# Kernel optimization log

Hardware: AMD Instinct MI355X
Metric: run time of the kernel (lower is better)

Reference implementation:

```python
import math
import functools
import jax
import jax.numpy as jnp
from jax import lax
import numpy as np

D_MODEL = 4096
BATCH = 4
SEQ = 2048
DEPTH = 2
DEC_BATCH = 8
DEC_SEQ = 4
PAST_LEN = 16384
PAGE_SIZE = 128

D_MIX = D_MODEL
W_A = D_MIX // 4
A_GROUP = 128
A_HEADS = W_A // A_GROUP
A_CHUNK = 128
W_B = D_MIX // 2
DN_HEAD = 128
DN_HEADS = W_B // DN_HEAD
CONV_K = 4
DN_CONV_DIM = 3 * W_B
DN_CHUNK = 64
W_C = D_MIX - W_A - W_B
C_HEAD = 128
C_HEADS = W_C // C_HEAD
C_KV_HEADS = 2
C_GROUPS = C_HEADS // C_KV_HEADS
C_KV = C_KV_HEADS * C_HEAD
IDX_HEADS = 16
IDX_DIM = 64
TOPK_MAX = 256
Q_BLOCK = 128
EPS = 1e-6

IN_SPLITS = (W_A, W_A, W_A,
             DN_CONV_DIM, W_B, DN_HEADS, DN_HEADS,
             W_C, C_KV, C_KV, W_C,
             IDX_HEADS * IDX_DIM, IDX_DIM, IDX_HEADS)
D_IN = sum(IN_SPLITS)


def _rmsnorm(x, g):
    xf = x.astype(jnp.float32)
    y = xf * lax.rsqrt(jnp.mean(xf * xf, axis=-1, keepdims=True) + EPS)
    return (y * g.astype(jnp.float32)).astype(x.dtype)


def _layernorm(x, g):
    xf = x.astype(jnp.float32)
    mu = jnp.mean(xf, axis=-1, keepdims=True)
    d = xf - mu
    y = d * lax.rsqrt(jnp.mean(d * d, axis=-1, keepdims=True) + EPS)
    return (y * g.astype(jnp.float32)).astype(x.dtype)


def _l2norm(x):
    xf = x.astype(jnp.float32)
    return (xf * lax.rsqrt(jnp.sum(xf * xf, axis=-1, keepdims=True) + EPS)).astype(x.dtype)


def _split_in(p):
    points = np.cumsum(np.array(IN_SPLITS))[:-1].tolist()
    return jnp.split(p, points, axis=-1)


def _gather_rows(x, idx):
    return jax.vmap(lambda xb, ib: xb[ib])(x, idx)


def _causal_conv(x, prev, w):
    L = x.shape[1]
    xp = jnp.concatenate([prev, x], axis=1)
    y = xp[:, 0:L] * w[0]
    for j in range(1, CONV_K):
        y = y + xp[:, j:j + L] * w[j]
    return jax.nn.silu(y), xp[:, -(CONV_K - 1):]


def _chunk_mlp(u, v, w_s, b_s):
    B, L, _ = u.shape
    C = min(A_CHUNK, L)
    n = L // C
    vr = v.reshape(B, n, C, A_HEADS, A_GROUP)
    wm = jnp.where(jnp.tril(jnp.ones((C, C), bool)), w_s[:, :C, :C], 0.0)
    mixed = jnp.einsum('hts,bnshd->bnthd', wm, vr) + b_s[:, :C].T[None, None, :, :, None]
    return u * mixed.reshape(B, L, W_A)


def _gated_delta(q, k, v, g, beta, s0):
    out_dtype = v.dtype
    B, L, H, DK = q.shape
    DV = v.shape[-1]
    C = math.gcd(L, DN_CHUNK)
    n = L // C
    f = jnp.float32

    def chunks(t):
        t = t.astype(f).reshape((B, n, C, H) + t.shape[3:])
        return jnp.moveaxis(t, (1, 3), (0, 2))

    qc = chunks(q) * DK ** -0.5
    kc, vc, gc, bc = chunks(k), chunks(v), chunks(g), chunks(beta)
    G = jnp.cumsum(gc, axis=-1)
    incl = jnp.tril(jnp.ones((C, C), bool))
    strict = jnp.tril(jnp.ones((C, C), bool), -1)
    diff = G[..., :, None] - G[..., None, :]
    decay = jnp.where(incl, jnp.exp(jnp.where(incl, diff, 0.0)), 0.0)
    kb = kc * bc[..., None]
    a = jnp.where(strict, jnp.einsum('nbhcd,nbhsd->nbhcs', kb, kc) * decay, 0.0)
    eye = jnp.broadcast_to(jnp.eye(C, dtype=f), a.shape)
    rhs = jnp.concatenate([vc * bc[..., None], kb * jnp.exp(G)[..., None]], axis=-1)
    sol = lax.linalg.triangular_solve(eye + a, rhs, left_side=True, lower=True, unit_diagonal=True)
    uc, wc = sol[..., :DV], sol[..., DV:]
    attn = jnp.where(incl, jnp.einsum('nbhcd,nbhsd->nbhcs', qc, kc) * decay, 0.0)
    qg = qc * jnp.exp(G)[..., None]
    kg = kc * jnp.exp(G[..., -1:] - G)[..., None]
    gl = jnp.exp(G[..., -1])

    def step(s, xs):
        qg_i, kg_i, u_i, w_i, attn_i, gl_i = xs
        v_new = u_i - jnp.einsum('bhcd,bhde->bhce', w_i, s)
        o = jnp.einsum('bhcd,bhde->bhce', qg_i, s) + jnp.einsum('bhcs,bhse->bhce', attn_i, v_new)
        s = s * gl_i[..., None, None] + jnp.einsum('bhcd,bhce->bhde', kg_i, v_new)
        return s, o

    s_fin, o = lax.scan(step, s0.astype(f), (qg, kg, uc, wc, attn, gl))
    o = jnp.swapaxes(jnp.moveaxis(o, 0, 1), 2, 3).reshape(B, L, H, DV)
    return o.astype(out_dtype), s_fin.astype(s0.dtype)


def _indexer_topk(q_idx, w_idx, q_pos, k_idx, top_k):
    n_keys = k_idx.shape[1]
    logits = jnp.einsum('bthd,bld->bthl', q_idx, k_idx).astype(jnp.float32) * IDX_DIM ** -0.5
    w = w_idx.astype(jnp.float32) * IDX_HEADS ** -0.5
    score = jnp.einsum('bth,bthl->btl', w, jax.nn.relu(logits))
    causal = jnp.arange(n_keys, dtype=jnp.int32)[None, :] <= q_pos[:, None]
    score = jnp.where(causal[None], score, -jnp.inf)
    _, idx = lax.top_k(score, top_k)
    valid = idx <= q_pos[None, :, None]
    return idx, valid


def _sparse_attend(q, k_sel, v_sel, valid):
    s = jnp.einsum('bthgd,btkhd->bthgk', q, k_sel).astype(jnp.float32) * C_HEAD ** -0.5
    s = jnp.where(valid[:, :, None, None, :], s, -jnp.inf)
    p = jax.nn.softmax(s, axis=-1)
    return jnp.einsum('bthgk,btkhd->bthgd', p.astype(v_sel.dtype), v_sel)


def _dsa_prompt(q, k, v, q_idx, k_idx, w_idx):
    B, L = q.shape[:2]
    top_k = min(TOPK_MAX, L // 4)
    qb = min(Q_BLOCK, L)
    nb = L // qb

    def blocks(t):
        return jnp.moveaxis(t.reshape((B, nb, qb) + t.shape[2:]), 1, 0)

    pos = jnp.arange(L, dtype=jnp.int32).reshape(nb, qb)

    def one_block(xs):
        q_b, qi_b, wi_b, pos_b = xs
        idx, valid = _indexer_topk(qi_b, wi_b, pos_b, k_idx, top_k)
        return _sparse_attend(q_b, _gather_rows(k, idx), _gather_rows(v, idx), valid)

    o = lax.map(one_block, (blocks(q), blocks(q_idx), blocks(w_idx), pos))
    return jnp.moveaxis(o, 0, 1).reshape(B, L, W_C)


def _dsa_sample(q, k, v, q_idx, k_idx, w_idx, cache_k, cache_v, cache_kidx, page_table):
    B, T = q.shape[:2]
    past = page_table.shape[1] * PAGE_SIZE
    top_k = min(TOPK_MAX, (past + T) // 4)
    kidx_past = cache_kidx[page_table].reshape(B, past, IDX_DIM)
    kidx_all = jnp.concatenate([kidx_past.astype(k_idx.dtype), k_idx], axis=1)
    pos = past + jnp.arange(T, dtype=jnp.int32)
    idx, valid = _indexer_topk(q_idx, w_idx, pos, kidx_all, top_k)
    is_past = (idx < past)[..., None, None]
    pc = jnp.minimum(idx, past - 1)
    phys = jax.vmap(lambda pt, p: pt[p])(page_table, pc // PAGE_SIZE)
    off = pc % PAGE_SIZE
    nidx = jnp.clip(idx - past, 0, T - 1)
    k_sel = jnp.where(is_past, cache_k[phys, off].astype(k.dtype), _gather_rows(k, nidx))
    v_sel = jnp.where(is_past, cache_v[phys, off].astype(v.dtype), _gather_rows(v, nidx))
    return _sparse_attend(q, k_sel, v_sel, valid).reshape(B, T, W_C)


def _layer(x, c, w_ada, b_ada, g_norm, w_in, a_vnorm, a_ws, a_bs, dn_conv_w, dn_a_log, dn_dt_bias,
           dn_onorm, w_out, conv_prev, s0, attend):
    B, L, _ = x.shape
    m = jax.nn.silu(c) @ w_ada + b_ada
    shift, scale, gate = jnp.split(m[:, None, :], 3, axis=-1)
    h = _rmsnorm(x, g_norm) * (1 + scale) + shift
    (u_a, v_a, z_a, qkv_b, z_b, a_b, b_b, q_c, k_c, v_c, z_c, qi_c, ki_c, wi_c) = _split_in(h @ w_in)
    u_a = jax.nn.gelu(u_a)
    v_a = _layernorm(jax.nn.gelu(v_a), a_vnorm)
    y_a = _chunk_mlp(u_a, v_a, a_ws, a_bs) * jax.nn.silu(z_a)
    qkv_conv, conv_new = _causal_conv(qkv_b, conv_prev, dn_conv_w)
    q_b, k_b, v_b = jnp.split(qkv_conv, 3, axis=-1)
    hs = (B, L, DN_HEADS, DN_HEAD)
    g = -jnp.exp(dn_a_log.astype(jnp.float32)) * jax.nn.softplus(a_b.astype(jnp.float32) + dn_dt_bias.astype(jnp.float32))
    beta = jax.nn.sigmoid(b_b.astype(jnp.float32))
    o_b, s_new = _gated_delta(_l2norm(q_b.reshape(hs)), _l2norm(k_b.reshape(hs)), v_b.reshape(hs), g, beta, s0)
    y_b = (_rmsnorm(o_b, dn_onorm) * jax.nn.silu(z_b.reshape(hs))).reshape(B, L, W_B)
    k_rows = k_c.reshape(B, L, C_KV_HEADS, C_HEAD)
    v_rows = v_c.reshape(B, L, C_KV_HEADS, C_HEAD)
    o_c = attend(q_c.reshape(B, L, C_KV_HEADS, C_GROUPS, C_HEAD), k_rows, v_rows,
                 qi_c.reshape(B, L, IDX_HEADS, IDX_DIM), ki_c, wi_c)
    y_c = o_c * jax.nn.silu(z_c)
    mix = jnp.concatenate([y_a, y_b, y_c], axis=-1)
    x = x + gate * (mix @ w_out)
    return x, v_a, conv_new, s_new, k_rows, v_rows, ki_c


def setup_inputs(seed: int = 0) -> dict:
    key = jax.random.key(seed)
    ks = jax.random.split(key, 24)
    f = jnp.float32
    n_pages = PAST_LEN // PAGE_SIZE
    n_used = DEC_BATCH * n_pages
    n_pool = n_used + max(1, n_used // 4)
    page_table = jax.random.permutation(ks[0], n_pool)[:n_used].reshape(DEC_BATCH, n_pages).astype(jnp.int32)

    def nrm(k, shape, s=1.0):
        return s * jax.random.normal(k, shape, f)

    dt = jnp.exp(jax.random.uniform(ks[1], (DEPTH, DN_HEADS), f, math.log(1e-3), math.log(1e-1)))
    return {
        'x_prompt': nrm(ks[2], (BATCH, SEQ, D_MODEL)),
        'x_sample': nrm(ks[3], (DEC_BATCH, DEC_SEQ, D_MODEL)),
        'cache_k': nrm(ks[4], (DEPTH, n_pool, PAGE_SIZE, C_KV_HEADS, C_HEAD)),
        'cache_v': nrm(ks[5], (DEPTH, n_pool, PAGE_SIZE, C_KV_HEADS, C_HEAD)),
        'cache_kidx': nrm(ks[6], (DEPTH, n_pool, PAGE_SIZE, IDX_DIM)),
        'state_dn': nrm(ks[7], (DEPTH, DEC_BATCH, DN_HEADS, DN_HEAD, DN_HEAD), DN_HEAD ** -0.5),
        'state_conv': nrm(ks[8], (DEPTH, DEC_BATCH, CONV_K - 1, DN_CONV_DIM)),
        'page_table': page_table,
        'c_prompt': nrm(ks[9], (BATCH, D_MODEL)),
        'c_sample': nrm(ks[10], (DEC_BATCH, D_MODEL)),
        'w_ada': nrm(ks[11], (DEPTH, D_MODEL, 3 * D_MODEL), 0.5 * D_MODEL ** -0.5),
        'b_ada': nrm(ks[12], (DEPTH, 3 * D_MODEL), 0.02),
        'g_norm': 1.0 + nrm(ks[13], (DEPTH, D_MODEL), 0.02),
        'w_in': nrm(ks[14], (DEPTH, D_MODEL, D_IN), D_MODEL ** -0.5),
        'a_vnorm': 1.0 + nrm(ks[15], (DEPTH, W_A), 0.02),
        'a_ws': nrm(ks[16], (DEPTH, A_HEADS, A_CHUNK, A_CHUNK), 0.5 * A_CHUNK ** -0.5),
        'a_bs': 1.0 + nrm(ks[17], (DEPTH, A_HEADS, A_CHUNK), 0.02),
        'dn_conv_w': nrm(ks[18], (DEPTH, CONV_K, DN_CONV_DIM), CONV_K ** -0.5),
        'dn_a_log': jnp.log(jax.random.uniform(ks[19], (DEPTH, DN_HEADS), f, 1.0, 16.0)),
        'dn_dt_bias': dt + jnp.log(-jnp.expm1(-dt)),
        'dn_onorm': 1.0 + nrm(ks[20], (DEPTH, DN_HEAD), 0.02),
        'w_out': nrm(ks[21], (DEPTH, D_MIX, D_MODEL), D_MIX ** -0.5),
# ... rest of the reference not shown
```

## Files before the change

kernel.hip:

```cpp
#include <hip/hip_runtime.h>
#include <cstdio>
#include <cstdint>
namespace pg8 {
#define PG8_LAS __attribute__((address_space(3)))
typedef unsigned short bf16_t;
typedef short bf16x8 __attribute__((ext_vector_type(8)));
typedef float f32x4 __attribute__((ext_vector_type(4)));
typedef unsigned u32x4 __attribute__((ext_vector_type(4)));
constexpr int BM = 256, BK = 64, HALF = 128, HTB = HALF * BK * 2  , STAGE_BYTES = 8 * HTB, NXCD = 8, WGM = 8;

__host__ __device__ __forceinline__ int lds_byte(int r, int c) { const int st = (r >> 4) * 2 + (c >> 5), rr = r & 15, cc = c & 31, ob = rr * 64 + cc * 2; return st * 1024 + (ob ^ (((ob >> 9) & 1) << 5)); }
__host__ __device__ __forceinline__ void stage_rc(int b, int& R, int& C) { const int st = b / 1024, sb = b % 1024, swz = sb ^ (((sb >> 9) & 1) << 5); R = (st >> 1) * 16 + swz / 64; C = (st & 1) * 32 + (swz % 64) / 2; }
__host__ __device__ __forceinline__ int perm32(int rho) { const int n = rho >> 4, i = rho & 15; return 8 * (i >> 2) + 4 * n + (i & 3); }

struct Unit { int pm, pn; };
struct Gemm { const bf16_t* A; const bf16_t* Bt; int M, N, K; };

struct StaticOrder {
    int nM, nN, nwg, G, c;
    __host__ __device__ void init(int M, int N, int G_, int c_) { nM = M / BM; nN = N / BM; nwg = nM * nN; G = G_; c = c_; }
    __host__ __device__ bool next(int i, Unit& u) const {
        const long L = (long)i * G + c; if (L >= nwg) return false;
        int wgid = (int)L; { const int q = nwg / NXCD, r = nwg % NXCD, xcd = wgid % NXCD, off = wgid / NXCD; wgid = (xcd < r ? xcd * (q + 1) : r * (q + 1) + (xcd - r) * q) + off; }
        const int nig = WGM * nN, gid = wgid / nig, fm = gid * WGM, gsz = (nM - fm) < WGM ? (nM - fm) : WGM;
// ... 526 lines not shown
                        const int seg = pn >> 2, cc = (pn & 3) * 256 + cl;
                        if (seg < 2) {
#pragma unroll
                            for (int e = 0; e < 8; e += 2) { const f32x2 g2 = gelu_pk((f32x2){v[e], v[e + 1]}); v[e] = g2.x; v[e + 1] = g2.y; }
                        } else {
#pragma unroll
                            for (int e = 0; e < 8; e += 2) { const f32x2 g2 = silu_pk((f32x2){v[e], v[e + 1]}); v[e] = g2.x; v[e + 1] = g2.y; }
                        }
                        bf16* base = (bf16*)(ws + (seg == 0 ? WS_UA : seg == 1 ? WS_VA : WS_ZA));
                        st_bf16(base + (size_t)r * 1024 + cc, v);
                    } else if (pn < 36) {
                        const int cc = (pn - 12) * 256 + cl;
                        st_bf16((bf16*)(ws + WS_QKVB) + (size_t)r * 6144 + cc, v);
                        if (r < PT) { const int t = r & 2047; if (t >= 2045) st_f32(out + O_PCONV + ((size_t)(l * 4 + (r >> 11)) * 3 + (t - 2045)) * 6144 + cc, v); }
                        else { const int rs = r - PT, t = rs & 3; if (t >= 1) st_f32(out + O_SCONV + ((size_t)(l * 8 + (rs >> 2)) * 3 + (t - 1)) * 6144 + cc, v); }
                    } else if (pn < 44) {
#pragma unroll
                        for (int e = 0; e < 8; e += 2) { const f32x2 g2 = silu_pk((f32x2){v[e], v[e + 1]}); v[e] = g2.x; v[e + 1] = g2.y; }
                        st_bf16((bf16*)(ws + WS_ZB) + (size_t)r * 2048 + (pn - 36) * 256 + cl, v);
                    } else if (pn < 48) {
                        st_bf16((bf16*)(ws + WS_QC) + (size_t)r * 1024 + (pn - 44) * 256 + cl, v);
                    } else if (pn < 50) {
                        const bool isv = pn == 49;
                        st_bf16((bf16*)(ws + (isv ? WS_VC : WS_KC)) + (size_t)r * 256 + cl, v);
                        if (r < PT) st_f32(out + (isv ? O_PV : O_PK) + ((size_t)l * PT + r) * 256 + cl, v);
                        else st_f32(out + (isv ? O_SV : O_SK) + ((size_t)l * ST + (r - PT)) * 256 + cl, v);
                    } else if (pn < 54) {
#pragma unroll
                        for (int e = 0; e < 8; e += 2) { const f32x2 g2 = silu_pk((f32x2){v[e], v[e + 1]}); v[e] = g2.x; v[e + 1] = g2.y; }
                        st_bf16((bf16*)(ws + WS_ZC) + (size_t)r * 1024 + (pn - 50) * 256 + cl, v);
                    } else if (pn < 58) {
                        st_bf16((bf16*)(ws + WS_QI) + (size_t)r * 1024 + (pn - 54) * 256 + cl, v);
                    } else {
                        if (cl < 64) {
                            st_bf16((bf16*)(ws + WS_KI) + (size_t)r * 64 + cl, v);
                            if (r < PT) st_f32(out + O_PKI + ((size_t)l * PT + r) * 64 + cl, v);
                            else st_f32(out + O_SKI + ((size_t)l * ST + (r - PT)) * 64 + cl, v);
                        } else if (cl < 80) st_f32((float*)(ws + WS_WI) + (size_t)r * 16 + (cl - 64), v);
                        else if (cl < 112) st_f32((float*)(ws + WS_AB) + (size_t)r * 32 + (cl - 80), v);
                    }
                }
            }
    }
};

struct EpiOut {
    static constexpr bool PERM = true, AFTER_DRAIN = false;
    const CAS Params* pp; int l;
    __device__ __forceinline__ void operator()(const pg8::f32x4 (&acc)[2][2][4][2], const pg8::Unit& u, int wr, int wc, int fr, int fq) const {
        const CAS Params* q = pp; asm volatile("" : "+s"(q));
        const float* const xp = q->in[I_XP];
        const float* const MOD = (const float*)(q->ws + WS_MOD); bf16* const X = (bf16*)(q->ws + WS_X);
        const int cb = u.pn * 256 + wc * 32 + 8 * fq;
#pragma unroll
        for (int ai = 0; ai < 2; ++ai)
#pragma unroll
            for (int mp = 0; mp < 2; ++mp) {
                f32x4 xv[2][4], gv[2][4];
#pragma unroll
                for (int k = 0; k < 2; ++k) {
                    const int m = mp * 2 + k;
                    const int r = u.pm * 256 + ai * 128 + wr * 64 + m * 16 + fr;
                    const float* gate = MOD + (size_t)(l * 12 + modrow(r)) * 12288 + 8192;
#pragma unroll
                    for (int bj = 0; bj < 2; ++bj) {
                        const int cc = cb + bj * 128;
                        gv[k][bj * 2] = *(const f32x4*)(gate + cc); gv[k][bj * 2 + 1] = *(const f32x4*)(gate + cc + 4);
                        if (l == 0) { const float* xo = xp + (size_t)r * DM + cc; xv[k][bj * 2] = *(const f32x4*)xo; xv[k][bj * 2 + 1] = *(const f32x4*)(xo + 4); }
                        else { const u32x4 w = *(const u32x4*)(X + (size_t)r * DM + cc);
                            xv[k][bj * 2] = (f32x4){__uint_as_float(w.x << 16), __uint_as_float(w.x & 0xFFFF0000u), __uint_as_float(w.y << 16), __uint_as_float(w.y & 0xFFFF0000u)};
                            xv[k][bj * 2 + 1] = (f32x4){__uint_as_float(w.z << 16), __uint_as_float(w.z & 0xFFFF0000u), __uint_as_float(w.w << 16), __uint_as_float(w.w & 0xFFFF0000u)}; }
                    }
                }
#pragma unroll
                for (int k = 0; k < 2; ++k) {
                    const int m = mp * 2 + k;
                    const int r = u.pm * 256 + ai * 128 + wr * 64 + m * 16 + fr;
#pragma unroll
                    for (int bj = 0; bj < 2; ++bj) {
                        const f32x4 o0 = xv[k][bj * 2] + gv[k][bj * 2] * acc[ai][bj][m][0], o1 = xv[k][bj * 2 + 1] + gv[k][bj * 2 + 1] * acc[ai][bj][m][1];
                        *(u32x4*)(X + (size_t)r * DM + cb + bj * 128) = (u32x4){pk2(o0[0], o0[1]), pk2(o0[2], o0[3]), pk2(o1[0], o1[1]), pk2(o1[2], o1[3])};
                    }
                }
            }
    }
};

__device__ __forceinline__ void outproj_sample_all(const Ctx& c, int l) {
    const int lane = c.lane, m = lane & 15, quad = lane >> 4, wave = c.wave;
    LAS f32x4* red = (LAS f32x4*)opq(c.lds);
    for (int n0 = (int)blockIdx.x * 16; n0 < DM; n0 += (int)gridDim.x * 16) {
        const int kb = wave * 512;
        const bf16* A0 = c.w<bf16>(WS_MIX) + (size_t)(PT + m) * DM + kb + quad * 8; const bf16* A1 = A0 + (size_t)16 * DM;
        const bf16* Bp = c.w<bf16>(WS_WOUTT) + (size_t)l * DM * DM + (size_t)(n0 + m) * DM + kb + quad * 8;
        f32x4 acc0 = {0.f, 0.f, 0.f, 0.f}, acc1 = {0.f, 0.f, 0.f, 0.f};
#pragma unroll 8
        for (int k0 = 0; k0 < 512; k0 += 32) {
            const bf16x8 a0 = *(const bf16x8*)(A0 + k0), a1 = *(const bf16x8*)(A1 + k0), bb = *(const bf16x8*)(Bp + k0);
            acc0 = __builtin_amdgcn_mfma_f32_16x16x32_bf16(a0, bb, acc0, 0, 0, 0);
            acc1 = __builtin_amdgcn_mfma_f32_16x16x32_bf16(a1, bb, acc1, 0, 0, 0);
        }
        __syncthreads();
        red[(wave * 2 + 0) * 64 + lane] = acc0; red[(wave * 2 + 1) * 64 + lane] = acc1;
        __syncthreads();
        if (wave < 2) {
            f32x4 sum = red[wave * 64 + lane];
#pragma unroll
            for (int w = 1; w < 8; ++w) sum += red[(w * 2 + wave) * 64 + lane];
            bf16* X = c.w<bf16>(WS_X); const float* MOD = c.w<float>(WS_MOD);
            const int cc = n0 + m;
#pragma unroll
            for (int i = 0; i < 4; ++i) {
                const int r = PT + wave * 16 + 4 * quad + i;
                const float gate = MOD[(size_t)(l * 12 + modrow(r)) * 12288 + 8192 + cc];
                const float xo = (l == 0) ? c.f(I_XS)[(size_t)(r - PT) * DM + cc] : bf2f(X[(size_t)r * DM + cc]);
                X[(size_t)r * DM + cc] = (bf16)f2bf(xo + gate * sum[i]);
            }
        }
    }
}

__device__ __forceinline__ void mixA_unit(const Ctx& c, int l, int a) {
    const int b = a >> 7, chunk = (a >> 3) & 15, hh = a & 7, r0 = b * 2048 + chunk * 128;
    LAS unsigned char* WmB = opq(c.lds);
    LAS unsigned char* vT = opq(c.lds + 36864);
    LAS float* mixed = opq((LAS float*)(c.lds + 73728));
    LAS float* st_mean = opq((LAS float*)(c.lds + 73728 + 67584));
    LAS float* st_rstd = st_mean + 128;
    const bf16* VA = c.w<bf16>(WS_VA) + (size_t)r0 * 1024; const bf16* UA = c.w<bf16>(WS_UA) + (size_t)r0 * 1024; const bf16* ZA = c.w<bf16>(WS_ZA) + (size_t)r0 * 1024;
    const int lane = c.lane, wave = c.wave, m = lane & 15, quad = lane >> 4;
#pragma unroll
    for (int half = 0; half < 2; ++half) {
        u32x4 raw[8][2];
// ... 132 lines not shown
    const float* cw = c.f(I_CONVW) + (size_t)l * 4 * 6144;
    float* QN = c.w<float>(WS_QN); float* KN = c.w<float>(WS_KN); float* VV = c.w<float>(WS_VV);
#pragma unroll 2
    for (int it = 0; it < 12; ++it) {
        const int t = it & 3, k = 3 * c.wave + (it >> 2);
        const int r = PT + sb * 4 + t;
        const int c4 = (c.lane + 64 * k) * 4;
        float y[4] = {0.f, 0.f, 0.f, 0.f};
#pragma unroll
        for (int j = 0; j < 4; ++j) {
            const int tp = t - 3 + j;
            float x[4];
            if (tp >= 0) { const u32x2 p = *(const u32x2*)(QKVB + (size_t)(r - 3 + j) * 6144 + c4); x[0] = bf2f(p.x & 0xffffu); x[1] = bf2f(p.x >> 16); x[2] = bf2f(p.y & 0xffffu); x[3] = bf2f(p.y >> 16); }
            else { const f32x4 p = *(const f32x4*)(c.f(I_SCONV) + ((size_t)(l * 8 + sb) * 3 + (3 + tp)) * 6144 + c4); x[0] = p[0]; x[1] = p[1]; x[2] = p[2]; x[3] = p[3]; }
            const f32x4 w = *(const f32x4*)(cw + j * 6144 + c4);
#pragma unroll
            for (int e = 0; e < 4; ++e) y[e] += x[e] * w[e];
        }
#pragma unroll
        for (int e = 0; e < 4; ++e) y[e] = silu_f(y[e]);
        const int which = k >> 3;
        if (which < 2) {
            const float ss = half_sum(y[0] * y[0] + y[1] * y[1] + y[2] * y[2] + y[3] * y[3], c.lane >> 5);
            const float rn = rsqrtf(ss + 1e-6f);
#pragma unroll
            for (int e = 0; e < 4; ++e) y[e] *= rn;
        }
        float* dst = (which == 0 ? QN : which == 1 ? KN : VV) + (size_t)r * 2048 + (c4 & 2047);
        *(f32x4*)dst = (f32x4){y[0], y[1], y[2], y[3]};
    }
    if (c.wave == 0 && c.lane < 16) {
#pragma unroll
        for (int t = 0; t < 4; ++t) {
            const int r = PT + sb * 4 + t;
            const float a = c.w<float>(WS_AB)[(size_t)r * 32 + c.lane], bb = c.w<float>(WS_AB)[(size_t)r * 32 + 16 + c.lane];
            const float xx = a + c.f(I_DTB)[l * 16 + c.lane];
            const float sp = xx > 20.f ? xx : log1pf(expf(xx));
            c.w<float>(WS_G)[(size_t)r * 16 + c.lane] = -expf(c.f(I_ALOG)[l * 16 + c.lane]) * sp;
            c.w<float>(WS_BETA)[(size_t)r * 16 + c.lane] = 1.0f / (1.0f + expf(-bb));
        }
    }
}

__device__ __forceinline__ bf16x8 frag2(const LAS unsigned char* p) {
    const u32x2 lo = *(const LAS u32x2*)p, hi = *(const LAS u32x2*)(p + 32);
    const u32x4 t = {lo.x, lo.y, hi.x, hi.y};
    return __builtin_bit_cast(bf16x8, t);
}
__device__ __forceinline__ bf16x8 pack8(const f32x4 a, const f32x4 b) {
    const u32x4 t = {pg8::cvt_pk_bf16(a[0], a[1]), pg8::cvt_pk_bf16(a[2], a[3]), pg8::cvt_pk_bf16(b[0], b[1]), pg8::cvt_pk_bf16(b[2], b[3])};
    return __builtin_bit_cast(bf16x8, t);
}

struct DpIn { unsigned xq[11], xk[11], xv[11]; float wq[4][2], wk[4][2], wv[4][2]; float ab0, ab1; };
__device__ __forceinline__ void dp_load(const Ctx& c, int l, int b, int chunk, int h, DpIn& I) {
    const int lane = c.lane, wave = c.wave;
    const bf16* base = c.w<bf16>(WS_QKVB) + (size_t)(b * 2048) * 6144 + h * 128 + 2 * lane;
    const int t0 = chunk * 64 + 8 * wave;
#pragma unroll
    for (int jr = 0; jr < 11; ++jr) {
        const int p = t0 - 3 + jr;
        if (p >= 0) { const bf16* rp = base + (size_t)p * 6144; I.xq[jr] = *(const unsigned*)rp; I.xk[jr] = *(const unsigned*)(rp + 2048); I.xv[jr] = *(const unsigned*)(rp + 4096); }
        else { I.xq[jr] = 0u; I.xk[jr] = 0u; I.xv[jr] = 0u; }
    }
    const float* cw = c.f(I_CONVW) + (size_t)l * 4 * 6144 + h * 128 + 2 * lane;
#pragma unroll
    for (int j = 0; j < 4; ++j) { I.wq[j][0] = cw[j * 6144]; I.wq[j][1] = cw[j * 6144 + 1]; I.wk[j][0] = cw[j * 6144 + 2048]; I.wk[j][1] = cw[j * 6144 + 2049]; I.wv[j][0] = cw[j * 6144 + 4096]; I.wv[j][1] = cw[j * 6144 + 4097]; }
    I.ab0 = 0.f; I.ab1 = 0.f;
    if (wave == 0) { const float* AB = c.w<float>(WS_AB) + (size_t)(b * 2048 + chunk * 64 + lane) * 32; I.ab0 = AB[h]; I.ab1 = AB[16 + h]; }
}
__device__ __forceinline__ void dp_body(const Ctx& c, int l, int b, int chunk, int h, const DpIn& I) {
    LAS unsigned char* qs = opq(c.lds);
    LAS unsigned char* ks = opq(c.lds + 18432);
    LAS float* rhs = opq((LAS float*)(c.lds + 36864));
    LAS float* a_s = opq((LAS float*)(c.lds + 102400));
    LAS unsigned char* kgT = opq(c.lds + 118784);
    LAS float* Gs = opq((LAS float*)(c.lds + 139264));
    LAS float* betas = Gs + 64;
    unsigned char* rec = c.ws() + WS_REC + (size_t)((b * 16 + h) * 32 + chunk) * REC_BYTES;
    const int lane = c.lane, wave = c.wave, m = lane & 15, quad = lane >> 4;
    const unsigned (&xq)[11] = I.xq; const unsigned (&xk)[11] = I.xk; const unsigned (&xv)[11] = I.xv;
    const float (&wq)[4][2] = I.wq; const float (&wk)[4][2] = I.wk; const float (&wv)[4][2] = I.wv;
    if (wave == 0) {
        const float xx = I.ab0 + c.f(I_DTB)[l * 16 + h];
        const float sp = xx > 20.f ? xx : log1pf(expf(xx));
        float G = -expf(c.f(I_ALOG)[l * 16 + h]) * sp;
#pragma unroll
        for (int o = 1; o < 64; o <<= 1) { const float t = lane_get(G, lane - o); if (lane >= o) G += t; }
        Gs[lane] = G; betas[lane] = 1.0f / (1.0f + expf(-I.ab1));
    }
    __syncthreads();
    {
        const float Gl = Gs[63];
        unsigned* QGr = (unsigned*)(rec + REC_QG);
#pragma unroll
        for (int i = 0; i < 8; ++i) {
            const int tt = 8 * wave + i;
            float q0 = 0.f, q1 = 0.f, k0 = 0.f, k1 = 0.f, v0 = 0.f, v1 = 0.f;
#pragma unroll
            for (int j = 0; j < 4; ++j) {
                q0 += wq[j][0] * bf2f(xq[i + j] & 0xffffu); q1 += wq[j][1] * bf2f(xq[i + j] >> 16);
                k0 += wk[j][0] * bf2f(xk[i + j] & 0xffffu); k1 += wk[j][1] * bf2f(xk[i + j] >> 16);
                v0 += wv[j][0] * bf2f(xv[i + j] & 0xffffu); v1 += wv[j][1] * bf2f(xv[i + j] >> 16);
            }
            q0 = silu_f(q0); q1 = silu_f(q1); k0 = silu_f(k0); k1 = silu_f(k1); v0 = silu_f(v0); v1 = silu_f(v1);
            const float rq = rsqrtf(wave_sum(q0 * q0 + q1 * q1) + 1e-6f), rk = rsqrtf(wave_sum(k0 * k0 + k1 * k1) + 1e-6f);
            q0 *= rq; q1 *= rq; k0 *= rk; k1 *= rk;
            const float G = Gs[tt], be = betas[tt], eG = __expf(G), eGl = __expf(Gl - G);
            ((LAS unsigned*)qs)[tt * 72 + lane] = pg8::cvt_pk_bf16(q0, q1);
            ((LAS unsigned*)ks)[tt * 72 + lane] = pg8::cvt_pk_bf16(k0, k1);
            *(LAS f32x2*)(rhs + tt * 256 + 2 * lane) = (f32x2){v0 * be, v1 * be};
            *(LAS f32x2*)(rhs + tt * 256 + 128 + 2 * lane) = (f32x2){k0 * be * eG, k1 * be * eG};
            ((LAS bf16*)kgT)[(2 * lane) * (REC_PK / 2) + tt] = (bf16)f2bf(k0 * eGl);
            ((LAS bf16*)kgT)[(2 * lane + 1) * (REC_PK / 2) + tt] = (bf16)f2bf(k1 * eGl);
            const float sq = 0.08838834764831845f * eG;
            QGr[tt * (REC_PW / 4) + lane] = pg8::cvt_pk_bf16(q0 * sq, q1 * sq);
        }
    }
    __syncthreads();
#pragma unroll 1
    for (int i = 0; i < 4; ++i) {
        const int job = wave * 4 + i, which = job >> 4, mi = (job >> 2) & 3, ni = job & 3;
        const LAS unsigned char* Ar = (which ? qs : ks) + (mi * 16 + m) * 288 + quad * 16;
        const LAS unsigned char* Br = ks + (ni * 16 + m) * 288 + quad * 16;
        f32x4 acc = {0.f, 0.f, 0.f, 0.f};
#pragma unroll
        for (int kq = 0; kq < 4; ++kq) acc = __builtin_amdgcn_mfma_f32_16x16x32_bf16(*(const LAS bf16x8*)(Ar + kq * 64), *(const LAS bf16x8*)(Br + kq * 64), acc, 0, 0, 0);
        const int s = ni * 16 + m; const float Gsv = Gs[s];
#pragma unroll
        for (int e = 0; e < 4; ++e) {
            const int cc = mi * 16 + 4 * quad + e;
            const float dec = __expf(Gs[cc] - Gsv);
            if (which == 0) a_s[cc * 64 + s] = (s < cc) ? betas[cc] * acc[e] * dec : 0.f;
            else *(bf16*)(rec + REC_AT + cc * REC_PK + s * 2) = (bf16)f2bf((s <= cc) ? acc[e] * 0.08838834764831845f * dec : 0.f);
        }
    }
    __syncthreads();
    if (wave < 4) {
        const int j = c.tid;
        float sol[64];
        f32x4 ar0[16], ar1[16];
#define DP_LDROW(R, cc) do { _Pragma("unroll") for (int _s = 0; _s < ((cc) + 3) / 4; ++_s) R[_s] = *(const LAS f32x4*)(a_s + (cc) * 64 + 4 * _s); } while (0)
#define DP_ROW(R, cc) do { float x0 = rhs[(cc) * 256 + j], x1 = 0.f, x2 = 0.f, x3 = 0.f; \
            _Pragma("unroll") for (int _s = 0; _s < ((cc) + 3) / 4; ++_s) { \
                if (4 * _s + 0 < (cc)) x0 -= R[_s][0] * sol[4 * _s + 0]; if (4 * _s + 1 < (cc)) x1 -= R[_s][1] * sol[4 * _s + 1]; \
                if (4 * _s + 2 < (cc)) x2 -= R[_s][2] * sol[4 * _s + 2]; if (4 * _s + 3 < (cc)) x3 -= R[_s][3] * sol[4 * _s + 3]; } \
            sol[cc] = (x0 + x1) + (x2 + x3); rhs[(cc) * 256 + j] = sol[cc]; } while (0)
        DP_LDROW(ar0, 1);
#pragma unroll
        for (int cc = 0; cc < 64; cc += 2) {
            DP_LDROW(ar1, cc + 1); __builtin_amdgcn_sched_barrier(0);
            DP_ROW(ar0, cc); __builtin_amdgcn_sched_barrier(0);
            if (cc + 2 < 64) DP_LDROW(ar0, cc + 2);
            __builtin_amdgcn_sched_barrier(0);
            DP_ROW(ar1, cc + 1); __builtin_amdgcn_sched_barrier(0);
        }
#undef DP_LDROW
#undef DP_ROW
    } else {
        const int t2 = c.tid - 256;
#pragma unroll
        for (int off = t2 * 16; off < 128 * REC_PK; off += 256 * 16) *(u32x4*)(rec + REC_KGT + off) = *(const LAS u32x4*)(kgT + off);
        if (t2 == 0) *(float*)(rec + REC_GL) = __expf(Gs[63]);
    }
    __syncthreads();
}
__device__ __forceinline__ void dp_copyout(const Ctx& c, int b, int chunk, int h) {
    LAS float* rhs = opq((LAS float*)(c.lds + 36864));
    {
        unsigned char* rec = c.ws() + WS_REC + (size_t)((b * 16 + h) * 32 + chunk) * REC_BYTES;
        f32x4* Ur = (f32x4*)(rec + REC_U);
#pragma unroll
        for (int k = 0; k < 4; ++k) {
            const int i4 = c.tid + 512 * k;
            const int n4 = i4 & 3, qd = (i4 >> 2) & 3, ii = (i4 >> 4) & 3, mt = (i4 >> 6) & 3, ws = i4 >> 8;
            Ur[i4] = *(const LAS f32x4*)(rhs + (mt * 16 + 4 * qd + ii) * 256 + ws * 16 + 4 * n4);
        }
#pragma unroll
        for (int k = 0; k < 2; ++k) {
            const int p = c.tid + 512 * k, cc = p >> 4, d8 = (p & 15) * 8;
            const f32x4 w0 = *(const LAS f32x4*)(rhs + cc * 256 + 128 + d8), w1 = *(const LAS f32x4*)(rhs + cc * 256 + 128 + d8 + 4);
            *(u32x4*)(rec + REC_W + cc * REC_PW + d8 * 2) = (u32x4){pg8::cvt_pk_bf16(w0[0], w0[1]), pg8::cvt_pk_bf16(w0[2], w0[3]), pg8::cvt_pk_bf16(w1[0], w1[1]), pg8::cvt_pk_bf16(w1[2], w1[3])};
        }
    }
}

__device__ __forceinline__ void glds16_asm(const void* gsrc, unsigned lds_dst) {
    unsigned keep;
    asm volatile("s_mov_b32 %0, m0\n\ts_mov_b32 m0, %2\n\ts_nop 0\n\tglobal_load_lds_dwordx4 %1, off\n\ts_mov_b32 m0, %0" : "=&s"(keep) : "v"(gsrc), "s"(lds_dst) : "memory");
}
template <int DRY>
__device__ __forceinline__ void dscan_unit(const Ctx& c, int l, int b, int h) {
    const int lane = c.lane, wave = c.wave, m = lane & 15, quad = lane >> 4;
    const unsigned char* recs = c.ws() + WS_REC + (size_t)((b * 16 + h) * 32) * REC_BYTES;
    LAS unsigned char* bufs = opq(c.lds);
    LAS float* ssb = opq((LAS float*)(c.lds + 2 * REC_A_BYTES));
    LAS unsigned char* zl = opq(c.lds + 2 * REC_A_BYTES + 4096 + wave * 2048);
    const unsigned zl_addr = (unsigned)(2 * REC_A_BYTES + 4096 + wave * 2048);
    f32x4 S[8];
#pragma unroll
    for (int t = 0; t < 8; ++t) S[t] = (f32x4){0.f, 0.f, 0.f, 0.f};
    const float onv = c.f(I_ONORM)[l * 128 + 16 * wave + m];
    const bf16* ZB = c.w<bf16>(WS_ZB); bf16* MIX = DRY ? c.w<bf16>(WS_END) : c.w<bf16>(WS_MIX);
    __syncthreads();
#define DSCAN_DMA(ch, bufp) do { int _l3 = lane; asm volatile("" : "+v"(_l3)); const unsigned char* _src = recs + (size_t)(ch) * REC_BYTES + _l3 * 16; \
        for (int _k = wave; _k < REC_A_KB; _k += 8) glds16_asm(_src + _k * 1024, (unsigned)((bufp) + _k * 1024)); } while (0)
#define DSCAN_Z(ch) do { int _l3 = lane; asm volatile("" : "+v"(_l3)); const bf16* _zs = ZB + ((size_t)(b * 2048 + (ch) * 64) + (_l3 >> 1)) * 2048 + h * 128 + 16 * wave + 8 * (_l3 & 1); \
        glds16_asm(_zs, zl_addr); glds16_asm(_zs + 32 * 2048, zl_addr + 1024u); } while (0)
#define DSCAN_U(ch, U) do { const float* _Ur = (const float*)(recs + (size_t)(ch) * REC_BYTES + REC_U) + wave * 1024 + lane; \
        _Pragma("unroll") for (int _mt = 0; _mt < 4; ++_mt) _Pragma("unroll") for (int _i = 0; _i < 4; ++_i) U[_mt][_i] = _Ur[(_mt * 4 + _i) * 64]; } while (0)
    f32x4 ucur[4], unxt[4];
    DSCAN_DMA(0, 0); DSCAN_U(0, ucur);
    const float glv = *(const float*)(recs + (size_t)(lane & 31) * REC_BYTES + REC_GL);
    __builtin_amdgcn_s_waitcnt(0);
    __syncthreads();
#pragma unroll 1
    for (int ch = 0; ch < 32; ++ch) {
        const LAS unsigned char* buf = bufs + (ch & 1) * REC_A_BYTES;
        const unsigned char* rec = recs + (size_t)ch * REC_BYTES;
        const float gl = rlf(glv, ch);
        const size_t rowb = (size_t)(b * 2048 + ch * 64);
        if (ch + 1 < 32) { if (DRY != 2) DSCAN_DMA(ch + 1, ((ch + 1) & 1) * REC_A_BYTES); if (DRY != 5) DSCAN_U(ch + 1, unxt); }
        if (DRY != 5) DSCAN_Z(ch);
// ... 57 lines not shown
            ssw[((m >> 2) * 16 + 4 * quad + (m & 3)) * 8 + wave] = mine;
        }
        __builtin_amdgcn_s_waitcnt(0);
        __builtin_amdgcn_s_barrier();
        asm volatile("" ::: "memory");
        if (DRY != 4) {
            const f32x4 p0 = *(const LAS f32x4*)(ssw + lane * 8), p1 = *(const LAS f32x4*)(ssw + lane * 8 + 4);
            const float ssr = ((p0[0] + p0[1]) + (p0[2] + p0[3])) + ((p1[0] + p1[1]) + (p1[2] + p1[3]));
            const float rsr = rsqrtf(ssr * (1.0f / 128.0f) + 1e-6f);
            unsigned zv[16]; float rsv[16];
#pragma unroll
            for (int mt = 0; mt < 4; ++mt)
#pragma unroll
                for (int i = 0; i < 4; ++i) { const int cc = mt * 16 + 4 * quad + i; zv[mt * 4 + i] = ((const LAS bf16*)zl)[cc * 16 + m]; rsv[mt * 4 + i] = lane_get(rsr, cc); }
            bf16* mp = MIX + rowb * DM + 1024 + h * 128 + 16 * wave;
#pragma unroll
            for (int mt = 0; mt < 4; ++mt)
#pragma unroll
                for (int i = 0; i < 4; ++i) { const int cc = mt * 16 + 4 * quad + i;
                    mp[(unsigned)(cc * DM + m)] = (bf16)f2bf(o[mt][i] * rsv[mt * 4 + i] * onv * bf2f(zv[mt * 4 + i])); }
        }
#pragma unroll
        for (int mt = 0; mt < 4; ++mt) ucur[mt] = unxt[mt];
    }
#undef DSCAN_DMA
#undef DSCAN_Z
#undef DSCAN_U
    int lane2 = lane; asm volatile("" : "+v"(lane2));
    float* sout = (DRY ? c.w<float>(WS_END) + (size_t)64 * MiB / 4 : c.out() + O_PDN) + ((size_t)(l * 4 + b) * 16 + h) * 16384 + (4 * (lane2 >> 4)) * 128 + 16 * wave + (lane2 & 15);
#pragma unroll
    for (int t = 0; t < 8; ++t)
#pragma unroll
        for (int i = 0; i < 4; ++i) sout[(t * 16 + i) * 128] = S[t][i];
    asm volatile("s_waitcnt vmcnt(0)" ::: "memory");
    __syncthreads();
}

__device__ __forceinline__ void dsa_index_unit(const Ctx& c, int l, int b, int qb);
__device__ __forceinline__ void ssc_unit(const Ctx& c, int l, int sb, int ksp);
#ifndef REPU_PHASE
#define REPU_PHASE 0
#define REPU_LO 0
#define REPU_HI 0
#endif
constexpr int M1_NX = 16, M1_NI = 256, M1_NS = 128, M1_ND = 1024, M1_NA = 512, M1_TOTAL = M1_NX + M1_NI + M1_NS + M1_ND + M1_NA;
__device__ __forceinline__ void m1_dispatch(const Ctx& c, int l, int u) {
    if (u < M1_NX) { if (u < 8) mixA_sample(c, l, u); else mixB_prep(c, l, u - 8); return; }
    u -= M1_NX;
    if (u < M1_NI) { dsa_index_unit(c, l, u & 3, 63 - (u >> 2)); return; }
    u -= M1_NI;
    if (u < M1_NS) { ssc_unit(c, l, u >> 4, u & 15); return; }
    u -= M1_NS;
    if (u < M1_ND) {
        const int pb_ = u >> 8, pc_ = (u >> 3) & 31, ph_ = u & 7;
        DpIn A; dp_load(c, l, pb_, pc_, ph_, A); dp_body(c, l, pb_, pc_, ph_, A);
        DpIn B; dp_load(c, l, pb_, pc_, ph_ + 8, B);
        asm volatile("" ::: "memory");
        dp_copyout(c, pb_, pc_, ph_); __syncthreads();
        dp_body(c, l, pb_, pc_, ph_ + 8, B); dp_copyout(c, pb_, pc_, ph_ + 8);
    }
    else mixA_unit(c, l, u - M1_ND);
}
__device__ __forceinline__ void phase_M1(Ctx& c, int l, int q, const XcdBarrier& bar) {
    for (;;) {
        const int u = next_unit(c, q);
        if (u >= M1_TOTAL) break;
        m1_dispatch(c, l, u);
    }
#if REPU_PHASE == 1
    if (l == 0) xcd_barrier(bar, c.tid == 0);
    if (l == 0) for (;;) {
        const int u = next_unit(c, q + 32);
        if (u >= REPU_HI - REPU_LO) break;
        m1_dispatch(c, l, REPU_LO + u);
    }
#endif
}

__device__ __forceinline__ void delta_unit(const Ctx& c, int l, bool smp, int b, int h) {
    const int nt = smp ? 4 : 2048, row0 = smp ? PT + b * 4 : b * 2048;
    const int j = c.tid & 127, rg = c.tid >> 7;
    LAS float* kb = opq((LAS float*)c.lds);
    LAS float* qb = kb + 2048; LAS float* vb = qb + 2048; LAS float* ob = vb + 2048;
    LAS float* red = ob + 2048;
    LAS float* red2 = red + 512;
    LAS float* gb = red2 + 512;
    LAS float* bb = gb + 16;
    const float* QN = c.w<float>(WS_QN); const float* KN = c.w<float>(WS_KN); const float* VV = c.w<float>(WS_VV);
    float S[32];
    float* sout = smp ? c.out() + O_SDN + ((size_t)(l * 8 + b) * 16 + h) * 16384 : c.out() + O_PDN + ((size_t)(l * 4 + b) * 16 + h) * 16384;
    if (smp) { const float* s0 = c.f(I_SDN) + ((size_t)(l * 8 + b) * 16 + h) * 16384;
#pragma unroll
        for (int ii = 0; ii < 32; ++ii) S[ii] = s0[(rg * 32 + ii) * 128 + j]; }
    else {
#pragma unroll
        for (int ii = 0; ii < 32; ++ii) S[ii] = 0.f; }
    const float on = c.f(I_ONORM)[l * 128 + (c.lane)], on2 = c.f(I_ONORM)[l * 128 + 64 + c.lane];
    const bf16* ZB = c.w<bf16>(WS_ZB); bf16* MIX = c.w<bf16>(WS_MIX);
    for (int t0 = 0; t0 < nt; t0 += 16) {
        const int nb = (nt - t0) < 16 ? (nt - t0) : 16;
        __syncthreads();
        for (int e = c.tid; e < nb * 128; e += 512) { const int tt = e >> 7, cc = e & 127; const size_t o = (size_t)(row0 + t0 + tt) * 2048 + h * 128 + cc; kb[e] = KN[o]; qb[e] = QN[o]; vb[e] = VV[o]; }
        if (c.tid < nb) { gb[c.tid] = c.w<float>(WS_G)[(size_t)(row0 + t0 + c.tid) * 16 + h]; bb[c.tid] = c.w<float>(WS_BETA)[(size_t)(row0 + t0 + c.tid) * 16 + h]; }
        __syncthreads();
        for (int tt = 0; tt < nb; ++tt) {
            const float a = __expf(gb[tt]), be = bb[tt];
            const LAS float* kr = kb + tt * 128 + rg * 32; const LAS float* qr = qb + tt * 128 + rg * 32;
            float part = 0.f;
#pragma unroll
            for (int i4 = 0; i4 < 8; ++i4) { const f32x4 k4 = *(const LAS f32x4*)(kr + 4 * i4); part += S[4 * i4] * k4[0] + S[4 * i4 + 1] * k4[1] + S[4 * i4 + 2] * k4[2] + S[4 * i4 + 3] * k4[3]; }
            red[rg * 128 + j] = part;
            __syncthreads();
// ... 508 lines not shown
```

Before: 3.511 ms.

## Hoist per-tile gate loads in out-proj epilogue; drop DeltaNet prep load prefetch

The output-projection epilogue now loads the adaLN gate vector once per tile, using the tile's first row, instead of once per row. This relies on every row of a 256-row tile mapping to the same modulation row. The DeltaNet chunk-prep unit is merged back into a single function, removing the software prefetch that loaded the second head's conv inputs while the first head's results were copied out. This lowers register pressure but gives up overlap of those global loads.

```diff
diff --git a/kernel.hip b/kernel.hip
--- a/kernel.hip
+++ b/kernel.hip
@@ -602,20 +602,21 @@
         const float* const xp = q->in[I_XP];
         const float* const MOD = (const float*)(q->ws + WS_MOD); bf16* const X = (bf16*)(q->ws + WS_X);
         const int cb = u.pn * 256 + wc * 32 + 8 * fq;
+        f32x4 gv[4];
+        { const float* gate = MOD + (size_t)(l * 12 + modrow(u.pm * 256)) * 12288 + 8192 + cb;
+          gv[0] = *(const f32x4*)gate; gv[1] = *(const f32x4*)(gate + 4); gv[2] = *(const f32x4*)(gate + 128); gv[3] = *(const f32x4*)(gate + 132); }
 #pragma unroll
         for (int ai = 0; ai < 2; ++ai)
 #pragma unroll
             for (int mp = 0; mp < 2; ++mp) {
-                f32x4 xv[2][4], gv[2][4];
+                f32x4 xv[2][4];
 #pragma unroll
                 for (int k = 0; k < 2; ++k) {
                     const int m = mp * 2 + k;
                     const int r = u.pm * 256 + ai * 128 + wr * 64 + m * 16 + fr;
-                    const float* gate = MOD + (size_t)(l * 12 + modrow(r)) * 12288 + 8192;
 #pragma unroll
                     for (int bj = 0; bj < 2; ++bj) {
                         const int cc = cb + bj * 128;
-                        gv[k][bj * 2] = *(const f32x4*)(gate + cc); gv[k][bj * 2 + 1] = *(const f32x4*)(gate + cc + 4);
                         if (l == 0) { const float* xo = xp + (size_t)r * DM + cc; xv[k][bj * 2] = *(const f32x4*)xo; xv[k][bj * 2 + 1] = *(const f32x4*)(xo + 4); }
                         else { const u32x4 w = *(const u32x4*)(X + (size_t)r * DM + cc);
                             xv[k][bj * 2] = (f32x4){__uint_as_float(w.x << 16), __uint_as_float(w.x & 0xFFFF0000u), __uint_as_float(w.y << 16), __uint_as_float(w.y & 0xFFFF0000u)};
@@ -628,7 +629,7 @@
                     const int r = u.pm * 256 + ai * 128 + wr * 64 + m * 16 + fr;
 #pragma unroll
                     for (int bj = 0; bj < 2; ++bj) {
-                        const f32x4 o0 = xv[k][bj * 2] + gv[k][bj * 2] * acc[ai][bj][m][0], o1 = xv[k][bj * 2 + 1] + gv[k][bj * 2 + 1] * acc[ai][bj][m][1];
+                        const f32x4 o0 = xv[k][bj * 2] + gv[bj * 2] * acc[ai][bj][m][0], o1 = xv[k][bj * 2 + 1] + gv[bj * 2 + 1] * acc[ai][bj][m][1];
                         *(u32x4*)(X + (size_t)r * DM + cb + bj * 128) = (u32x4){pk2(o0[0], o0[1]), pk2(o0[2], o0[3]), pk2(o1[0], o1[1]), pk2(o1[2], o1[3])};
                     }
                 }
@@ -867,24 +868,7 @@
     return __builtin_bit_cast(bf16x8, t);
 }
 
-struct DpIn { unsigned xq[11], xk[11], xv[11]; float wq[4][2], wk[4][2], wv[4][2]; float ab0, ab1; };
-__device__ __forceinline__ void dp_load(const Ctx& c, int l, int b, int chunk, int h, DpIn& I) {
-    const int lane = c.lane, wave = c.wave;
-    const bf16* base = c.w<bf16>(WS_QKVB) + (size_t)(b * 2048) * 6144 + h * 128 + 2 * lane;
-    const int t0 = chunk * 64 + 8 * wave;
-#pragma unroll
-    for (int jr = 0; jr < 11; ++jr) {
-        const int p = t0 - 3 + jr;
-        if (p >= 0) { const bf16* rp = base + (size_t)p * 6144; I.xq[jr] = *(const unsigned*)rp; I.xk[jr] = *(const unsigned*)(rp + 2048); I.xv[jr] = *(const unsigned*)(rp + 4096); }
-        else { I.xq[jr] = 0u; I.xk[jr] = 0u; I.xv[jr] = 0u; }
-    }
-    const float* cw = c.f(I_CONVW) + (size_t)l * 4 * 6144 + h * 128 + 2 * lane;
-#pragma unroll
-    for (int j = 0; j < 4; ++j) { I.wq[j][0] = cw[j * 6144]; I.wq[j][1] = cw[j * 6144 + 1]; I.wk[j][0] = cw[j * 6144 + 2048]; I.wk[j][1] = cw[j * 6144 + 2049]; I.wv[j][0] = cw[j * 6144 + 4096]; I.wv[j][1] = cw[j * 6144 + 4097]; }
-    I.ab0 = 0.f; I.ab1 = 0.f;
-    if (wave == 0) { const float* AB = c.w<float>(WS_AB) + (size_t)(b * 2048 + chunk * 64 + lane) * 32; I.ab0 = AB[h]; I.ab1 = AB[16 + h]; }
-}
-__device__ __forceinline__ void dp_body(const Ctx& c, int l, int b, int chunk, int h, const DpIn& I) {
+__device__ __forceinline__ void dprep_unit(const Ctx& c, int l, int b, int chunk, int h) {
     LAS unsigned char* qs = opq(c.lds);
     LAS unsigned char* ks = opq(c.lds + 18432);
     LAS float* rhs = opq((LAS float*)(c.lds + 36864));
@@ -894,15 +878,28 @@
     LAS float* betas = Gs + 64;
     unsigned char* rec = c.ws() + WS_REC + (size_t)((b * 16 + h) * 32 + chunk) * REC_BYTES;
     const int lane = c.lane, wave = c.wave, m = lane & 15, quad = lane >> 4;
-    const unsigned (&xq)[11] = I.xq; const unsigned (&xk)[11] = I.xk; const unsigned (&xv)[11] = I.xv;
-    const float (&wq)[4][2] = I.wq; const float (&wk)[4][2] = I.wk; const float (&wv)[4][2] = I.wv;
+    const int row0 = b * 2048 + chunk * 64;
+    const bf16* base = c.w<bf16>(WS_QKVB) + (size_t)(b * 2048) * 6144 + h * 128 + 2 * lane;
+    const int t0 = chunk * 64 + 8 * wave;
+    unsigned xq[11], xk[11], xv[11];
+#pragma unroll
+    for (int jr = 0; jr < 11; ++jr) {
+        const int p = t0 - 3 + jr;
+        if (p >= 0) { const bf16* rp = base + (size_t)p * 6144; xq[jr] = *(const unsigned*)rp; xk[jr] = *(const unsigned*)(rp + 2048); xv[jr] = *(const unsigned*)(rp + 4096); }
+        else { xq[jr] = 0u; xk[jr] = 0u; xv[jr] = 0u; }
+    }
+    float wq[4][2], wk[4][2], wv[4][2];
+    const float* cw = c.f(I_CONVW) + (size_t)l * 4 * 6144 + h * 128 + 2 * lane;
+#pragma unroll
+    for (int j = 0; j < 4; ++j) { wq[j][0] = cw[j * 6144]; wq[j][1] = cw[j * 6144 + 1]; wk[j][0] = cw[j * 6144 + 2048]; wk[j][1] = cw[j * 6144 + 2049]; wv[j][0] = cw[j * 6144 + 4096]; wv[j][1] = cw[j * 6144 + 4097]; }
     if (wave == 0) {
-        const float xx = I.ab0 + c.f(I_DTB)[l * 16 + h];
+        const float* AB = c.w<float>(WS_AB) + (size_t)(row0 + lane) * 32;
+        const float xx = AB[h] + c.f(I_DTB)[l * 16 + h];
         const float sp = xx > 20.f ? xx : log1pf(expf(xx));
         float G = -expf(c.f(I_ALOG)[l * 16 + h]) * sp;
 #pragma unroll
         for (int o = 1; o < 64; o <<= 1) { const float t = lane_get(G, lane - o); if (lane >= o) G += t; }
-        Gs[lane] = G; betas[lane] = 1.0f / (1.0f + expf(-I.ab1));
+        Gs[lane] = G; betas[lane] = 1.0f / (1.0f + expf(-AB[16 + h]));
     }
     __syncthreads();
     {
@@ -979,11 +976,7 @@
         if (t2 == 0) *(float*)(rec + REC_GL) = __expf(Gs[63]);
     }
     __syncthreads();
-}
-__device__ __forceinline__ void dp_copyout(const Ctx& c, int b, int chunk, int h) {
-    LAS float* rhs = opq((LAS float*)(c.lds + 36864));
     {
-        unsigned char* rec = c.ws() + WS_REC + (size_t)((b * 16 + h) * 32 + chunk) * REC_BYTES;
         f32x4* Ur = (f32x4*)(rec + REC_U);
 #pragma unroll
         for (int k = 0; k < 4; ++k) {
@@ -1147,12 +1140,7 @@
     if (u < M1_NS) { ssc_unit(c, l, u >> 4, u & 15); return; }
     u -= M1_NS;
     if (u < M1_ND) {
-        const int pb_ = u >> 8, pc_ = (u >> 3) & 31, ph_ = u & 7;
-        DpIn A; dp_load(c, l, pb_, pc_, ph_, A); dp_body(c, l, pb_, pc_, ph_, A);
-        DpIn B; dp_load(c, l, pb_, pc_, ph_ + 8, B);
-        asm volatile("" ::: "memory");
-        dp_copyout(c, pb_, pc_, ph_); __syncthreads();
-        dp_body(c, l, pb_, pc_, ph_ + 8, B); dp_copyout(c, pb_, pc_, ph_ + 8);
+        dprep_unit(c, l, u >> 8, (u >> 3) & 31, u & 7); __syncthreads(); dprep_unit(c, l, u >> 8, (u >> 3) & 31, (u & 7) + 8);
     }
     else mixA_unit(c, l, u - M1_ND);
 }
```

Result: no change. 3.490 ms (-0.6%).
